# Optimization experiments

Hardware: AMD Instinct MI355X
Metric: run time of the kernel (lower is better)

Reference implementation:

```python
"""Hybrid bidirectional encoder trunk: DEPTH layers of parallel head groups.

Each layer: sandwich-normalised token-mixing sub-layer, then a sandwich-normalised
SwiGLU channel mixer. The token mixer runs three head groups side by side on the
same RMS-normalised input through ONE combined input projection:
  A) FNet Fourier mixing: real part of the orthonormal 2-D DFT over
     (positions, group channels) for 4 channel groups of 64
  B) gMLP spatial gating: u * (W_s v + b) with a dense 128x128 position-mixing
     matrix per head (4 heads of 64) applied within 128-position chunks
  C) grouped-query attention (8 q heads, 2 kv heads, head_dim 64) with per-head
     RMS-normalised q/k and 2-D axial rotary positions (row = t // GRID_W,
     col = t % GRID_W), bidirectional, swept in 128-query blocks
Group outputs are RMS-normalised per group, scaled by a learned gain,
concatenated and mapped by ONE output projection.

Inputs: x (BATCH, SEQ, D_MODEL) float32 plus per-layer parameters stacked on a
leading DEPTH axis. Output: (BATCH, SEQ, D_MODEL).
"""
import jax, jax.numpy as jnp
from jax import lax

D_MODEL = 1024
BATCH = 8
SEQ = 4096
DEPTH = 2

GRID_W = 64
HEAD_DIM = 64
FNET_GROUPS = 4
FNET_WIDTH = FNET_GROUPS * HEAD_DIM
SGU_HEADS = 4
SGU_WIDTH = SGU_HEADS * HEAD_DIM
SGU_CHUNK = 128
N_Q_HEADS = 8
N_KV_HEADS = 2
Q_PER_KV = N_Q_HEADS // N_KV_HEADS
Q_WIDTH = N_Q_HEADS * HEAD_DIM
KV_WIDTH = N_KV_HEADS * HEAD_DIM
Q_BLOCK = 128
ROPE_THETA = 10000.0
ROPE_FREQS = HEAD_DIM // 4
D_MIX = FNET_WIDTH + SGU_WIDTH + Q_WIDTH
D_IN = FNET_WIDTH + 2 * SGU_WIDTH + Q_WIDTH + 2 * KV_WIDTH
D_FF = -(-8 * D_MODEL // (3 * 256)) * 256
EPS = 1e-6


def rmsnorm(x, g):
    xf = x.astype(jnp.float32)
    y = xf * lax.rsqrt(jnp.mean(xf * xf, axis=-1, keepdims=True) + EPS)
    return (y * g.astype(jnp.float32)).astype(x.dtype)


def layernorm(x, g):
    xf = x.astype(jnp.float32)
    mu = jnp.mean(xf, axis=-1, keepdims=True)
    var = jnp.mean(jnp.square(xf - mu), axis=-1, keepdims=True)
    y = (xf - mu) * lax.rsqrt(var + EPS)
    return (y * g.astype(jnp.float32)).astype(x.dtype)


def fourier_mix(h):
    b, s, _ = h.shape
    hg = h.reshape(b, s, FNET_GROUPS, HEAD_DIM).astype(jnp.float32)
    y = jnp.fft.fft2(hg, axes=(1, 3), norm="ortho").real
    return y.reshape(b, s, FNET_WIDTH).astype(h.dtype)


def spatial_gating(z, w_s, b_s, g_v):
    b, s, _ = z.shape
    z = jax.nn.gelu(z)
    u, v = z[..., :SGU_WIDTH], z[..., SGU_WIDTH:]
    v = layernorm(v, g_v)
    v = v.reshape(b, s // SGU_CHUNK, SGU_CHUNK, SGU_HEADS, HEAD_DIM)
    sv = jnp.einsum('hpq,bnqhc->bnphc', w_s.astype(v.dtype), v) + b_s.T[:, :, None].astype(v.dtype)
    return u * sv.reshape(b, s, SGU_WIDTH)


def axial_rope_tables(s, dtype):
    rows = s // GRID_W
    row = jnp.repeat(jnp.arange(rows), GRID_W).astype(jnp.float32)
    col = jnp.tile(jnp.arange(GRID_W), rows).astype(jnp.float32)
    freqs = ROPE_THETA ** (-jnp.arange(ROPE_FREQS, dtype=jnp.float32) / ROPE_FREQS)
    ang_r = row[:, None] * freqs
    ang_c = col[:, None] * freqs
    return (jnp.cos(ang_r).astype(dtype), jnp.sin(ang_r).astype(dtype),
            jnp.cos(ang_c).astype(dtype), jnp.sin(ang_c).astype(dtype))


def rope_half(x, cos, sin):
    x1, x2 = x[..., :ROPE_FREQS], x[..., ROPE_FREQS:]
    c, sn = cos[:, None, :], sin[:, None, :]
    return jnp.concatenate([x1 * c - x2 * sn, x2 * c + x1 * sn], axis=-1)


def apply_axial_rope(x, tabs):
    cos_r, sin_r, cos_c, sin_c = tabs
    half = HEAD_DIM // 2
    return jnp.concatenate([rope_half(x[..., :half], cos_r, sin_r),
                            rope_half(x[..., half:], cos_c, sin_c)], axis=-1)


def gqa_attention(q, k, v, g_q, g_k, tabs):
    b, s, _ = q.shape
    q = rmsnorm(q.reshape(b, s, N_Q_HEADS, HEAD_DIM), g_q)
    k = rmsnorm(k.reshape(b, s, N_KV_HEADS, HEAD_DIM), g_k)
    v = v.reshape(b, s, N_KV_HEADS, HEAD_DIM)
    q = apply_axial_rope(q, tabs)
    k = apply_axial_rope(k, tabs)
    qb = q.reshape(b, s // Q_BLOCK, Q_BLOCK, N_KV_HEADS, Q_PER_KV, HEAD_DIM).transpose(1, 0, 2, 3, 4, 5)
    scale = HEAD_DIM ** -0.5

    def block(qblk):
        sc = jnp.einsum('bqkgd,bskd->bkgqs', qblk, k).astype(jnp.float32) * scale
        p = jax.nn.softmax(sc, axis=-1).astype(v.dtype)
        return jnp.einsum('bkgqs,bskd->bqkgd', p, v)

    o = lax.map(block, qb)
    return o.transpose(1, 0, 2, 3, 4, 5).reshape(b, s, Q_WIDTH)


def hybrid_mixer(h, w_in, sgu_w, sgu_b, sgu_g, g_q, g_k, g_mix, w_out, tabs):
    z = h @ w_in
    o0 = FNET_WIDTH
    o1 = o0 + 2 * SGU_WIDTH
    o2 = o1 + Q_WIDTH
    o3 = o2 + KV_WIDTH
    y_f = fourier_mix(z[..., :o0])
    y_s = spatial_gating(z[..., o0:o1], sgu_w, sgu_b, sgu_g)
    y_a = gqa_attention(z[..., o1:o2], z[..., o2:o3], z[..., o3:], g_q, g_k, tabs)
    a0 = FNET_WIDTH
    a1 = a0 + SGU_WIDTH
    y = jnp.concatenate([rmsnorm(y_f, g_mix[:a0]),
                         rmsnorm(y_s, g_mix[a0:a1]),
                         rmsnorm(y_a, g_mix[a1:])], axis=-1)
    return y @ w_out


def swiglu(h, w_gate, w_up, w_down):
    return (jax.nn.silu(h @ w_gate) * (h @ w_up)) @ w_down


def setup_inputs(seed: int = 0) -> dict:
    key = jax.random.key(seed)
    ks = jax.random.split(key, 17)
    f32 = jnp.float32

    def gain(k, shape):
        return (1.0 + 0.02 * jax.random.normal(k, shape, f32)).astype(f32)

    def dense(k, shape, fan_in):
        return (jax.random.normal(k, shape, f32) * fan_in ** -0.5).astype(f32)

    return {
        "x": jax.random.normal(ks[0], (BATCH, SEQ, D_MODEL), f32),
        "g_pre_mix": gain(ks[1], (DEPTH, D_MODEL)),
        "w_in": dense(ks[2], (DEPTH, D_MODEL, D_IN), D_MODEL),
        "sgu_w": dense(ks[3], (DEPTH, SGU_HEADS, SGU_CHUNK, SGU_CHUNK), SGU_CHUNK),
        "sgu_b": gain(ks[4], (DEPTH, SGU_HEADS, SGU_CHUNK)),
        "sgu_g": gain(ks[5], (DEPTH, SGU_WIDTH)),
        "g_q": gain(ks[6], (DEPTH, HEAD_DIM)),
        "g_k": gain(ks[7], (DEPTH, HEAD_DIM)),
        "g_mix": gain(ks[8], (DEPTH, D_MIX)),
        "w_out": dense(ks[9], (DEPTH, D_MIX, D_MODEL), D_MIX),
        "g_post_mix": gain(ks[10], (DEPTH, D_MODEL)),
        "g_pre_ffn": gain(ks[11], (DEPTH, D_MODEL)),
        "w_gate": dense(ks[12], (DEPTH, D_MODEL, D_FF), D_MODEL),
        "w_up": dense(ks[13], (DEPTH, D_MODEL, D_FF), D_MODEL),
        "w_down": dense(ks[14], (DEPTH, D_FF, D_MODEL), D_FF),
        "g_post_ffn": gain(ks[15], (DEPTH, D_MODEL)),
    }


def reference(x, g_pre_mix, w_in, sgu_w, sgu_b, sgu_g, g_q, g_k, g_mix, w_out,
              g_post_mix, g_pre_ffn, w_gate, w_up, w_down, g_post_ffn):
    tabs = axial_rope_tables(x.shape[1], x.dtype)
    for l in range(DEPTH):
        h = rmsnorm(x, g_pre_mix[l])
        m = hybrid_mixer(h, w_in[l], sgu_w[l], sgu_b[l], sgu_g[l], g_q[l], g_k[l],
                         g_mix[l], w_out[l], tabs)
        x = x + rmsnorm(m, g_post_mix[l])
        h = rmsnorm(x, g_pre_ffn[l])
        f = swiglu(h, w_gate[l], w_up[l], w_down[l])
        x = x + rmsnorm(f, g_post_ffn[l])
    return x
```

## Files before the change

kernel.hip:

```cpp
#include <hip/hip_runtime.h>
#include <hip/hip_cooperative_groups.h>
#include <hip/hip_bf16.h>
#include <cstdio>
#include <cstdint>
#include <cmath>
namespace cg = cooperative_groups;

#define LAS __attribute__((address_space(3)))
#define GAS __attribute__((address_space(1)))
typedef unsigned short bf16_t;
typedef short bf16x8 __attribute__((ext_vector_type(8)));
typedef float f32x4 __attribute__((ext_vector_type(4)));
typedef float f32x2 __attribute__((ext_vector_type(2)));
typedef unsigned u32x4 __attribute__((ext_vector_type(4)));
typedef unsigned u32x2 __attribute__((ext_vector_type(2)));

constexpr int NB = 8, SEQ = 4096, DM = 1024, MTOK = NB * SEQ, DIN = 1536, DFF = 2816, DEPTH = 2;
constexpr int ZP = 1280;
constexpr int ZC_U = 0, ZC_V = 256, ZC_Q = 512, ZC_K = 1024, ZC_VA = 1152;
constexpr int OP = 512;
constexpr float EPS = 1e-6f;
constexpr int NWAVES = 8, NTHR = 512;

constexpr size_t MiB = 1u << 20;
// ... 272 lines not shown
  const unsigned kdst = lds0 + LDS_K + wid * 1024, vdst = lds0 + LDS_V + wid * 1024;
  #define DMA_K(t, slot) glds16(ksrc + (long)(t) * KVBLK * ZP, (unsigned)__builtin_amdgcn_readfirstlane(kdst + (slot)))
  #define DMA_V(t, slot) glds16(vsrc + (long)(t) * KVBLK * ZP, (unsigned)__builtin_amdgcn_readfirstlane(vdst + (slot)))
  const int vb0 = (int)(lds0 + LDS_V) + ((lane >> 4) & 1) * 32 + (lane & 3) * 8 + (4 * hi + ((lane & 15) >> 2)) * 64;
  const char* Kbase = shm + LDS_K; bf16x8 kf[8];
  const lds_cptr shm3 = (lds_cptr)shm; const lds_cptr kp0 = shm3 + LDS_K + hi * 1024 + r32 * 16; const lds_cptr vp0 = shm3 + LDS_V + ((lane >> 4) & 1) * 32 + (lane & 3) * 8 + (4 * hi + ((lane & 15) >> 2)) * 64;
  constexpr int NT = SEQ / KVBLK;
  DMA_K(0, 0); DMA_V(0, 0); DMA_K(1, SLOTB);
  bf16x8 qr[4];
  {
    u32x4 raw[4];
    #pragma unroll
    for (int d0 = 0; d0 < 4; ++d0) raw[d0] = *reinterpret_cast<const u32x4*>(&Qw[(long)r32 * ZP + d0 * 16 + hi * 8]);
    float ss = 0.f;
    #pragma unroll
    for (int d0 = 0; d0 < 4; ++d0)
      #pragma unroll
      for (int e = 0; e < 4; ++e) { const float a = bflo(raw[d0][e]), c = bfhi(raw[d0][e]); ss += a * a + c * c; }
    ss += __shfl_xor(ss, 32);
    const float rinv = 1.0f / sqrtf(ss * (1.0f / 64.0f) + EPS);
    const int pos = q0 + wid * QBLK + r32, prow = pos >> 6, pcol = pos & 63;
    #pragma unroll
    for (int hf = 0; hf < 2; ++hf) {
      const int pp = hf ? pcol : prow;
      u32x4 w1, w2;
      #pragma unroll
      for (int e2 = 0; e2 < 4; ++e2) {
        float o1[2], o2[2];
        #pragma unroll
        for (int s = 0; s < 2; ++s) { const int e = 2 * e2 + s; const int i = 8 * hi + e;
          const float cs = ropec[pp * 16 + i], sn = ropes[pp * 16 + i];
          const unsigned wa = raw[2 * hf][e2], wb = raw[2 * hf + 1][e2];
          const float x1 = (s ? bfhi(wa) : bflo(wa)) * rinv * gq[32 * hf + i], x2 = (s ? bfhi(wb) : bflo(wb)) * rinv * gq[32 * hf + 16 + i];
          o1[s] = (x1 * cs - x2 * sn) * C2; o2[s] = (x2 * cs + x1 * sn) * C2; }
        w1[e2] = cvtpk_s(o1[0], o1[1]); w2[e2] = cvtpk_s(o2[0], o2[1]); }
      qr[2 * hf] = __builtin_bit_cast(bf16x8, w1); qr[2 * hf + 1] = __builtin_bit_cast(bf16x8, w2);
    }
  }
  float mhat = 0.f, l_reg = 0.f; f32x16 o[2]; o[0] = f32x16{}; o[1] = f32x16{}; f32x16 negm = f32x16{}; asm volatile("" : "+v"(negm));
  bool resc = false;
  #define START(P0, P1) do { const float rm = rowmax(P0, P1); resc = false; \
    { const float dl = rm; mhat = fadd_s(mhat, dl); \
      _Pragma("unroll") for (int r = 0; r < 16; ++r) { P0[r] = fsub_s(P0[r], dl); P1[r] = fsub_s(P1[r], dl); } \
      _Pragma("unroll") for (int r = 0; r < 16; ++r) negm[r] = -mhat; asm volatile("" : "+v"(negm)); } \
    _Pragma("unroll") for (int r = 0; r < 16; ++r) P0[r] = __builtin_amdgcn_exp2f(P0[r]); } while (0)
  #define RESC() do { if (resc) { asm volatile("s_waitcnt lgkmcnt(0)" ::: "memory"); \
      _Pragma("unroll") for (int d_ = 0; d_ < 2; ++d_) _Pragma("unroll") for (int r = 0; r < 16; ++r) o[d_][r] *= wsf[crow(r, hi)]; } } while (0)
  f32x16 pA0, pA1, pB0, pB1;
  int sl_prev = 0, sl_cur = 0, sl_next = SLOTB;
  #define ROT() do { sl_prev = sl_cur; sl_cur = sl_next; sl_next = (sl_next == (NSLOT - 1) * SLOTB) ? 0 : sl_next + SLOTB; } while (0)
  DMA_K(2, 2 * SLOTB);
  WAIT_BAR(3);
  qkt(pA0, pA1, Kbase, qr, negm, r32, hi); asm volatile("s_nop 15\n\ts_nop 7" : "+v"(pA0), "+v"(pA1));
  START(pA0, pA1);
  _Pragma("unroll") for (int r = 0; r < 16; ++r) pA1[r] = __builtin_amdgcn_exp2f(pA1[r]);
  WAIT_BAR(0);
  DMA_K(3, 0); DMA_V(1, SLOTB);
  ROT();
  kload8(kf, kp0 + sl_cur);
  WAIT_BAR(2);
  s16x4 vlo[8], vhi[8]; u32x4 pw0, pw1, pw2, pw3;
  #define PKW(P, B) cvtpk_s(P[B], P[B + 1])
  #define PAF(k) __builtin_bit_cast(bf16x8, pw##k)
  #define VFR(i) (bf16x8){vlo[i][0], vlo[i][1], vlo[i][2], vlo[i][3], vhi[i][0], vhi[i][1], vhi[i][2], vhi[i][3]}
  #define PIN(x) asm volatile("" : "+v"(x))
  #define MX3(a, b, c) __builtin_fmaxf(__builtin_fmaxf((a), (b)), (c))
  #define GAPA(MF, A0, A1, A2, A3, W0, W1, PW) do { MF; sacc += A0; sacc += A1; sacc += A2; sacc += A3; PIN(sacc); W0; W1; PIN(PW); SBAR(); } while (0)
  #define EX(v) __builtin_amdgcn_exp2f(v)
  #define GAPB(MF, X, B) do { MF; X[B] = EX(X[B]); X[B + 1] = EX(X[B + 1]); X[B + 2] = EX(X[B + 2]); X[B + 3] = EX(X[B + 3]); PIN(X); SBAR(); } while (0)
  #define VRD(i) do { vlo[i] = vtr(vp_ + (((i) >> 2) * 4096 + ((i) & 3) * 1024)); vhi[i] = vtr(vp_ + (((i) >> 2) * 4096 + ((i) & 3) * 1024 + 512)); } while (0)
  #define KRD(G, j) do { if (G) { kload2(kf, kp0 + sl_next, j); SBAR(); } } while (0)
  #define STEP(C0, C1, P0, P1, t, GK, GV, GL) do { SBAR(); \
    const lds_cptr vp_ = vp0 + sl_prev; \
    VRD(0); SBAR(); float sacc = (P0[0] + P0[1]); \
    GAPA(C0 = __builtin_amdgcn_mfma_f32_32x32x16_bf16(kf[0], qr[0], negm, 0, 0, 0), P0[2], P0[3], P0[4], P0[5],     pw0[0] = PKW(P0, 0), pw0[1] = PKW(P0, 2), pw0); \
    VRD(4); SBAR(); GAPA(C1 = __builtin_amdgcn_mfma_f32_32x32x16_bf16(kf[1], qr[0], negm, 0, 0, 0), P0[6], P0[7], P0[8], P0[9],     pw0[2] = PKW(P0, 4), pw0[3] = PKW(P0, 6), pw0); \
    VRD(1); SBAR(); GAPA(C0 = __builtin_amdgcn_mfma_f32_32x32x16_bf16(kf[2], qr[1], C0, 0, 0, 0),   P0[10], P0[11], P0[12], P0[13], pw1[0] = PKW(P0, 8), pw1[1] = PKW(P0, 10), pw1); \
    VRD(5); SBAR(); GAPA(C1 = __builtin_amdgcn_mfma_f32_32x32x16_bf16(kf[3], qr[1], C1, 0, 0, 0),   P0[14], P0[15], P1[0], P1[1],   pw1[2] = PKW(P0, 12), pw1[3] = PKW(P0, 14), pw1); \
    VRD(2); SBAR(); GAPA(C0 = __builtin_amdgcn_mfma_f32_32x32x16_bf16(kf[4], qr[2], C0, 0, 0, 0),   P1[2], P1[3], P1[4], P1[5],     pw2[0] = PKW(P1, 0), pw2[1] = PKW(P1, 2), pw2); \
    VRD(6); SBAR(); GAPA(C1 = __builtin_amdgcn_mfma_f32_32x32x16_bf16(kf[5], qr[2], C1, 0, 0, 0),   P1[6], P1[7], P1[8], P1[9],     pw2[2] = PKW(P1, 4), pw2[3] = PKW(P1, 6), pw2); \
    VRD(3); SBAR(); GAPA(C0 = __builtin_amdgcn_mfma_f32_32x32x16_bf16(kf[6], qr[3], C0, 0, 0, 0),   P1[10], P1[11], P1[12], P1[13], pw3[0] = PKW(P1, 8), pw3[1] = PKW(P1, 10), pw3); \
    VRD(7); SBAR(); GAPA(C1 = __builtin_amdgcn_mfma_f32_32x32x16_bf16(kf[7], qr[3], C1, 0, 0, 0),   P1[14], P1[15], 0.f, 0.f,       pw3[2] = PKW(P1, 12), pw3[3] = PKW(P1, 14), pw3); \
    l_reg += sacc; \
    if (GK) { DMA_K((t) + 3, sl_cur); } if (GV) { DMA_V((t) + 1, sl_next); } \
    { float a = MX3(C0[0], C0[1], C1[0]), b = MX3(C0[2], C0[3], C1[1]); a = MX3(a, C1[2], C1[3]); \
      _Pragma("unroll") for (int r = 4; r < 16; r += 4) { a = MX3(a, C0[r], C0[r + 1]); b = MX3(b, C0[r + 2], C0[r + 3]); a = MX3(a, C1[r], C1[r + 1]); b = MX3(b, C1[r + 2], C1[r + 3]); } \
      float rm = __builtin_fmaxf(a, b); { auto rr = __builtin_amdgcn_permlane32_swap(__float_as_uint(rm), __float_as_uint(rm), false, false); rm = __builtin_fmaxf(__uint_as_float(rr[0]), __uint_as_float(rr[1])); } \
      resc = false; \
      if (__builtin_expect(__any(rm > (float)THRL), 0)) { const float dl = __builtin_fmaxf(rm, 0.f); mhat += dl; \
        _Pragma("unroll") for (int r = 0; r < 16; ++r) { C0[r] -= dl; C1[r] -= dl; } \
        _Pragma("unroll") for (int r = 0; r < 16; ++r) negm[r] = -mhat; asm volatile("" : "+v"(negm)); \
        const float f = __builtin_amdgcn_exp2f(-dl); l_reg *= f; if (hi == 0) wsf[r32] = f; resc = true; } } \
    SBAR(); \
    GAPB(o[0] = __builtin_amdgcn_mfma_f32_32x32x16_bf16(PAF(0), VFR(0), o[0], 0, 0, 0), C0, 0); \
    GAPB(o[1] = __builtin_amdgcn_mfma_f32_32x32x16_bf16(PAF(0), VFR(4), o[1], 0, 0, 0), C0, 4); \
    KRD(GL, 0); GAPB(o[0] = __builtin_amdgcn_mfma_f32_32x32x16_bf16(PAF(1), VFR(1), o[0], 0, 0, 0), C0, 8); \
    KRD(GL, 1); GAPB(o[1] = __builtin_amdgcn_mfma_f32_32x32x16_bf16(PAF(1), VFR(5), o[1], 0, 0, 0), C0, 12); \
    KRD(GL, 2); GAPB(o[0] = __builtin_amdgcn_mfma_f32_32x32x16_bf16(PAF(2), VFR(2), o[0], 0, 0, 0), C1, 0); \
    KRD(GL, 3); GAPB(o[1] = __builtin_amdgcn_mfma_f32_32x32x16_bf16(PAF(2), VFR(6), o[1], 0, 0, 0), C1, 4); \
    GAPB(o[0] = __builtin_amdgcn_mfma_f32_32x32x16_bf16(PAF(3), VFR(3), o[0], 0, 0, 0), C1, 8); \
    GAPB(o[1] = __builtin_amdgcn_mfma_f32_32x32x16_bf16(PAF(3), VFR(7), o[1], 0, 0, 0), C1, 12); \
    } while (0)
  int t = 1;
  for (; t + 5 < NT; t += 2) {
    STEP(pB0, pB1, pA0, pA1, t, true, true, true);     WAIT_BAR(2); RESC(); ROT();
    STEP(pA0, pA1, pB0, pB1, t + 1, true, true, true); WAIT_BAR(2); RESC(); ROT();
  }
  #define ENDW(tt) do { if ((tt) + 3 < NT) { WAIT_BAR(2); } else if ((tt) + 2 < NT) { WAIT_BAR(1); } else { WAIT_BAR(0); } } while (0)
  for (; t + 1 < NT; t += 2) {
    STEP(pB0, pB1, pA0, pA1, t, (t + 3 < NT), (t + 1 < NT), (t + 1 < NT));         ENDW(t);     RESC(); ROT();
    STEP(pA0, pA1, pB0, pB1, t + 1, (t + 4 < NT), (t + 2 < NT), (t + 2 < NT));     ENDW(t + 1); RESC(); ROT();
  }
  STEP(pB0, pB1, pA0, pA1, NT - 1, false, false, false); RESC();
  { float sacc = pB0[0] + pB0[1]; _Pragma("unroll") for (int r = 2; r < 16; ++r) sacc += pB0[r]; _Pragma("unroll") for (int r = 0; r < 16; ++r) sacc += pB1[r]; l_reg += sacc;
    pw0 = (u32x4){PKW(pB0, 0), PKW(pB0, 2), PKW(pB0, 4), PKW(pB0, 6)}; pw1 = (u32x4){PKW(pB0, 8), PKW(pB0, 10), PKW(pB0, 12), PKW(pB0, 14)}; pw2 = (u32x4){PKW(pB1, 0), PKW(pB1, 2), PKW(pB1, 4), PKW(pB1, 6)}; pw3 = (u32x4){PKW(pB1, 8), PKW(pB1, 10), PKW(pB1, 12), PKW(pB1, 14)};
    SBAR(); pv(o, vb0 + sl_cur, PAF(0), PAF(1), PAF(2), PAF(3)); }
  #undef PKW
  #undef PAF
  #undef VFR
  #undef PIN
  #undef MX3
  #undef GAPA
  #undef GAPB
  #undef EX
  #undef VRD
  #undef KRD
  #undef STEP
  #undef ENDW
  { auto rr = __builtin_amdgcn_permlane32_swap(__float_as_uint(l_reg), __float_as_uint(l_reg), false, false); l_reg = __uint_as_float(rr[0]) + __uint_as_float(rr[1]); }
  if (hi == 0) wsf[32 + r32] = l_reg; asm volatile("s_waitcnt lgkmcnt(0)" ::: "memory");
  float rli[16];
  #pragma unroll
  for (int r = 0; r < 16; ++r) rli[r] = __builtin_amdgcn_rcpf(wsf[32 + crow(r, hi)]);
  bf16* Ow = O + (rowbase + q0 + wid * QBLK) * OP + h * 64;
  { bf16* stg = (bf16*)(shm + LDS_OST) + wid * 2048;
    #pragma unroll
    for (int r = 0; r < 16; ++r) { const int orow = crow(r, hi);
      #pragma unroll
      for (int d0 = 0; d0 < 2; ++d0) stg[orow * 64 + d0 * 32 + r32] = __float2bfloat16(o[d0][r] * rli[r]); }
    asm volatile("s_waitcnt lgkmcnt(0)" ::: "memory");
    #pragma unroll
    for (int i = 0; i < 4; ++i) { const int row = i * 8 + (lane >> 3), ch = lane & 7; const u32x4 v = *(const u32x4*)(stg + row * 64 + ch * 8); *(u32x4*)(Ow + (long)row * OP + ch * 8) = v; } }
  asm volatile("s_waitcnt lgkmcnt(0)\n\ts_barrier" ::: "memory");
  #undef DMA_K
  #undef DMA_V
  #undef START
  #undef RESC
  #undef ROT
}
#undef SBAR
#undef WAIT_BAR
}

constexpr int RING_BYTES = 131072, LDS_BYTES = 147456;
static_assert(attn_body::LDS_BYTES <= RING_BYTES, "attention scratch");

struct Args { const float* in[16]; float* out; unsigned char* ws; };
enum { I_X = 0, I_GPRE, I_WIN, I_SW, I_SB, I_SG, I_GQ, I_GK, I_GMIX, I_WOUT, I_GPOSTM, I_GPREF, I_WG, I_WU, I_WD, I_GPOSTF };

__device__ __forceinline__ void transpose_item(const float* W, int ldw, int k0, int n0, bf16_t* WT, int ldt, int drow0, LAS float* scr, int lane) {
#pragma unroll 8
    for (int i = 0; i < 32; ++i) { const int kk = 2 * i + (lane >> 5); scr[kk * 33 + (lane & 31)] = W[(size_t)(k0 + kk) * ldw + n0 + (lane & 31)]; }
    asm volatile("s_waitcnt lgkmcnt(0)" ::: "memory");
    const int c = lane & 7;
#pragma unroll
    for (int j = 0; j < 4; ++j) { const int n = (lane >> 3) + 8 * j; const LAS float* s = scr + (8 * c) * 33 + n;
        u32x4 o; o.x = pk2(s[0 * 33], s[1 * 33]); o.y = pk2(s[2 * 33], s[3 * 33]); o.z = pk2(s[4 * 33], s[5 * 33]); o.w = pk2(s[6 * 33], s[7 * 33]);
        *(u32x4*)(WT + (size_t)(drow0 + n) * ldt + k0 + 8 * c) = o; }
    asm volatile("s_waitcnt lgkmcnt(0)" ::: "memory");
}

__device__ __forceinline__ void resnorm_row(const bf16_t* mrow, const float* base, float* out, const float* gpost, const float* gnext, bf16_t* xn, int lane) {
    f32x4 xv[4]; float mv[4][4]; float ss = 0.f;
#pragma unroll
    for (int j = 0; j < 4; ++j) { const u32x2 w = *(const u32x2*)(mrow + 256 * j + 4 * lane); xv[j] = *(const f32x4*)(base + 256 * j + 4 * lane);
        mv[j][0] = bflo(w.x); mv[j][1] = bfhi(w.x); mv[j][2] = bflo(w.y); mv[j][3] = bfhi(w.y);
        ss += (mv[j][0] * mv[j][0] + mv[j][1] * mv[j][1]) + (mv[j][2] * mv[j][2] + mv[j][3] * mv[j][3]); }
    const float r1 = 1.0f / sqrtf(wave_sum(ss) * (1.0f / 1024.0f) + EPS); float s2 = 0.f;
#pragma unroll
    for (int j = 0; j < 4; ++j) { const f32x4 g = *(const f32x4*)(gpost + 256 * j + 4 * lane);
#pragma unroll
        for (int e = 0; e < 4; ++e) { xv[j][e] += mv[j][e] * r1 * g[e]; s2 += xv[j][e] * xv[j][e]; }
        *(f32x4*)(out + 256 * j + 4 * lane) = xv[j]; }
    if (xn) { const float r2 = 1.0f / sqrtf(wave_sum(s2) * (1.0f / 1024.0f) + EPS);
#pragma unroll
        for (int j = 0; j < 4; ++j) { const f32x4 g = *(const f32x4*)(gnext + 256 * j + 4 * lane);
            u32x2 w; w.x = pk2(xv[j][0] * r2 * g[0], xv[j][1] * r2 * g[1]); w.y = pk2(xv[j][2] * r2 * g[2], xv[j][3] * r2 * g[3]);
            *(u32x2*)(xn + 256 * j + 4 * lane) = w; } }
}

__device__ __forceinline__ void sgu_unit(int unit, const bf16_t* Z, const float* Ws, const float* bs, const float* gv, const float* gmix, bf16_t* Y, LAS unsigned char* lds, int tid) {
    const int lane = tid & 63, w = __builtin_amdgcn_readfirstlane(tid >> 6), fr = lane & 15, fq = lane >> 4;
    const int row0 = unit * 128;
    constexpr int VTP = 272;
    LAS unsigned char* VT = lds; LAS float* SS = (LAS float*)(lds + 256 * VTP);
    {
        const int r = tid >> 2, qd = tid & 3;
        const bf16_t* vp = Z + (size_t)(row0 + r) * ZP + ZC_V + 64 * qd;
        u32x4 raw[8]; float s = 0.f;
#pragma unroll
        for (int j = 0; j < 8; ++j) { raw[j] = *(const u32x4*)(vp + 8 * j);
#pragma unroll
            for (int e = 0; e < 4; ++e) s += bflo(raw[j][e]) + bfhi(raw[j][e]); }
        s += __shfl_xor(s, 1); s += __shfl_xor(s, 2);
        const float mu = s * (1.0f / 256.0f); float q = 0.f;
#pragma unroll
        for (int j = 0; j < 8; ++j)
#pragma unroll
            for (int e = 0; e < 4; ++e) { const float a = bflo(raw[j][e]) - mu, b = bfhi(raw[j][e]) - mu; q += a * a + b * b; }
        q += __shfl_xor(q, 1); q += __shfl_xor(q, 2);
        const float rstd = 1.0f / sqrtf(q * (1.0f / 256.0f) + EPS);
#pragma unroll
        for (int j = 0; j < 8; ++j)
#pragma unroll
            for (int e = 0; e < 4; ++e) { const int c = 64 * qd + 8 * j + 2 * e;
                const float a = (bflo(raw[j][e]) - mu) * rstd * gv[c], b = (bfhi(raw[j][e]) - mu) * rstd * gv[c + 1];
                *(LAS bf16_t*)(VT + c * VTP + r * 2) = (bf16_t)f2bf(a); *(LAS bf16_t*)(VT + (c + 1) * VTP + r * 2) = (bf16_t)f2bf(b); }
    }
    __syncthreads();
    const int h = w >> 1, cbase = 64 * h + 32 * (w & 1);
    bf16x8 bfr[2][4];
#pragma unroll
    for (int n = 0; n < 2; ++n)
#pragma unroll
        for (int kk = 0; kk < 4; ++kk) bfr[n][kk] = *(const LAS bf16x8*)(VT + (cbase + 16 * n + fr) * VTP + (32 * kk + 8 * fq) * 2);
    f32x4 acc[8][2];
    const float* Wh = Ws + (size_t)h * 128 * 128;
#pragma unroll
    for (int m = 0; m < 8; ++m) {
        acc[m][0] = (f32x4){0.f, 0.f, 0.f, 0.f}; acc[m][1] = (f32x4){0.f, 0.f, 0.f, 0.f};
#pragma unroll
        for (int kk = 0; kk < 4; ++kk) {
            const float* ap = Wh + (size_t)(16 * m + fr) * 128 + 32 * kk + 8 * fq;
            const f32x4 a0 = *(const f32x4*)ap, a1 = *(const f32x4*)(ap + 4);
            u32x4 aw; aw.x = pk2(a0[0], a0[1]); aw.y = pk2(a0[2], a0[3]); aw.z = pk2(a1[0], a1[1]); aw.w = pk2(a1[2], a1[3]);
            const bf16x8 af = __builtin_bit_cast(bf16x8, aw);
            acc[m][0] = __builtin_amdgcn_mfma_f32_16x16x32_bf16(bfr[0][kk], af, acc[m][0], 0, 0, 0);
            acc[m][1] = __builtin_amdgcn_mfma_f32_16x16x32_bf16(bfr[1][kk], af, acc[m][1], 0, 0, 0);
        }
    }
#pragma unroll
    for (int m = 0; m < 8; ++m) { const int p = 16 * m + fr; const float bias = bs[h * 128 + p]; float ss = 0.f;
#pragma unroll
        for (int n = 0; n < 2; ++n) { const int c = cbase + 16 * n + 4 * fq; const u32x2 uw = *(const u32x2*)(Z + (size_t)(row0 + p) * ZP + ZC_U + c);
            f32x4 v = acc[m][n]; v[0] = (v[0] + bias) * bflo(uw.x); v[1] = (v[1] + bias) * bfhi(uw.x); v[2] = (v[2] + bias) * bflo(uw.y); v[3] = (v[3] + bias) * bfhi(uw.y);
            acc[m][n] = v; ss += (v[0] * v[0] + v[1] * v[1]) + (v[2] * v[2] + v[3] * v[3]); }
        ss += __shfl_xor(ss, 16); ss += __shfl_xor(ss, 32);
        if (fq == 0) SS[w * 128 + p] = ss; }
    __syncthreads();
#pragma unroll
    for (int m = 0; m < 8; ++m) { const int p = 16 * m + fr; float tot = 0.f;
#pragma unroll
        for (int ww = 0; ww < 8; ++ww) tot += SS[ww * 128 + p];
        const float rr = 1.0f / sqrtf(tot * (1.0f / 256.0f) + EPS);
#pragma unroll
        for (int n = 0; n < 2; ++n) { const int c = cbase + 16 * n + 4 * fq; const f32x4 g = *(const f32x4*)(gmix + 256 + c); const f32x4 v = acc[m][n];
            u32x2 ow; ow.x = pk2(v[0] * rr * g[0], v[1] * rr * g[1]); ow.y = pk2(v[2] * rr * g[2], v[3] * rr * g[3]);
            *(u32x2*)(Y + (size_t)(row0 + p) * DM + 256 + c) = ow; } }
    __syncthreads();
}

__global__ void __launch_bounds__(NTHR, 2) hybrid_fwd(Args args) {
    extern __shared__ __attribute__((aligned(16))) unsigned char lds_raw[];
    cg::grid_group grid = cg::this_grid();
    LAS unsigned char* lds = (LAS unsigned char*)lds_raw;
    const int tid = threadIdx.x, lane = tid & 63, wave = __builtin_amdgcn_readfirstlane(tid >> 6);
    const int G = gridDim.x; const int bx = blockIdx.x; const int vcu = (G % 8 == 0) ? (bx % 8) * (G / 8) + bx / 8 : bx;
    const int gw = vcu * NWAVES + wave, NGW = G * NWAVES;
    unsigned char* ws = args.ws;
    float* ropec = (float*)(ws + WS_CTL); float* ropes = ropec + 1024;
    bf16_t* XN = (bf16_t*)(ws + WS_XN); bf16_t* MB = (bf16_t*)(ws + WS_MB); float* PP = (float*)(ws + WS_MB);
    bf16_t* HB = (bf16_t*)(ws + WS_H); bf16_t* Zm = (bf16_t*)(ws + WS_Z); bf16_t* ZFt = (bf16_t*)(ws + WS_ZF); bf16_t* OB = (bf16_t*)(ws + WS_O); bf16_t* Y = (bf16_t*)(ws + WS_Y);
    bf16_t* DFTM = (bf16_t*)(ws + WS_DFT);
    const float* x_in = args.in[I_X]; float* out = args.out;

    {
        LAS float* scr = (LAS float*)(lds + wave * 16384);
        constexpr int IT_IN = 16 * 40, IT_OUT = 16 * 32, IT_G = 16 * 88, IT_D = 44 * 32, IT_L = IT_IN + IT_OUT + 2 * IT_G + IT_D;
        for (int it = gw; it < DEPTH * IT_L; it += NGW) {
            const int l = it / IT_L; int r = it % IT_L; unsigned char* wl = ws + WS_W + (size_t)l * WL_SIZE;
            if (r < IT_IN) { const int kb = r / 40, nb = r % 40; transpose_item(args.in[I_WIN] + (size_t)l * DM * DIN, DIN, 64 * kb, 256 + 32 * nb, (bf16_t*)(wl + WL_IN), DM, 32 * nb, scr, lane); continue; } r -= IT_IN;
            if (r < IT_OUT) { const int kb = r / 32, nb = r % 32; transpose_item(args.in[I_WOUT] + (size_t)l * DM * DM, DM, 64 * kb, 32 * nb, (bf16_t*)(wl + WL_OUT), DM, 32 * nb, scr, lane); continue; } r -= IT_OUT;
            if (r < 2 * IT_G) { const int up = r >= IT_G; if (up) r -= IT_G; const int kb = r / 88, nb = r % 88; const int n0 = 32 * nb;
                transpose_item(args.in[up ? I_WU : I_WG] + (size_t)l * DM * DFF, DFF, 64 * kb, n0, (bf16_t*)(wl + WL_GU), DM, 256 * (n0 >> 7) + (n0 & 127) + (up ? 128 : 0), scr, lane); continue; } r -= 2 * IT_G;
            { const int kb = r / 32, nb = r % 32; transpose_item(args.in[I_WD] + (size_t)l * DFF * DM, DM, 64 * kb, 32 * nb, (bf16_t*)(wl + WL_DN), DFF, 32 * nb, scr, lane); }
        }
        {
            float sn64, cs64; sincospif((float)lane * (1.0f / 32.0f), &sn64, &cs64);
            for (int it = gw; it < DEPTH * 4096; it += NGW) {
                const int l = it >> 12, k = (it & 4095) >> 2, g = it & 3;
                const float wv = args.in[I_WIN][(size_t)l * DM * DIN + (size_t)k * DIN + 64 * g + lane];
                float ac = 0.f, as = 0.f;
#pragma unroll 8
                for (int c = 0; c < 64; ++c) { const float wc = __shfl(wv, c); const int idx = (c * lane) & 63; ac += wc * __shfl(cs64, idx); as += wc * __shfl(sn64, idx); }
                bf16_t* wf = (bf16_t*)(ws + WS_W + (size_t)l * WL_SIZE + WL_F);
                wf[(size_t)(64 * g + lane) * DM + k] = (bf16_t)f2bf(ac); wf[(size_t)(256 + 64 * g + lane) * DM + k] = (bf16_t)f2bf(as);
            }
        }
        if (bx == 0) { for (int i = tid; i < 1024; i += NTHR) { const int p = i >> 4, j = i & 15; const float fr_ = powf(10000.0f, -(float)j / 16.0f); const float ang = (float)p * fr_; ropec[i] = cosf(ang); ropes[i] = sinf(ang); } }
        { int lane_ = lane; asm volatile("" : "+v"(lane_)); const int lane = lane_;
        for (int m = gw; m < MTOK; m += NGW) {
            const float* xr = x_in + (size_t)m * DM; f32x4 v[4]; float ss = 0.f;
#pragma unroll
            for (int j = 0; j < 4; ++j) { v[j] = *(const f32x4*)(xr + 256 * j + 4 * lane); ss += (v[j][0] * v[j][0] + v[j][1] * v[j][1]) + (v[j][2] * v[j][2] + v[j][3] * v[j][3]); }
            const float r = 1.0f / sqrtf(wave_sum(ss) * (1.0f / 1024.0f) + EPS);
#pragma unroll
            for (int j = 0; j < 4; ++j) { const f32x4 g = *(const f32x4*)(args.in[I_GPRE] + 256 * j + 4 * lane);
                u32x2 w; w.x = pk2(v[j][0] * r * g[0], v[j][1] * r * g[1]); w.y = pk2(v[j][2] * r * g[2], v[j][3] * r * g[3]);
                *(u32x2*)(XN + (size_t)m * DM + 256 * j + 4 * lane) = w; }
        } }
        __syncthreads();
        {
            LAS unsigned* tab = (LAS unsigned*)lds;
            for (int j = tid; j < 4096; j += NTHR) { float s, c; sincospif((float)j * (1.0f / 2048.0f), &s, &c); tab[j] = f2bf(c) | (f2bf(-s) << 16); }
            __syncthreads();
            for (int it = vcu * NTHR + tid; it < 4096 * 512; it += G * NTHR) { const int k = it >> 9, n0 = (it & 511) * 8;
                unsigned t[8];
#pragma unroll
                for (int e = 0; e < 8; ++e) t[e] = tab[(k * (n0 + e)) & 4095];
                u32x4 cw, sw;
                cw.x = (t[0] & 0xffffu) | (t[1] << 16); cw.y = (t[2] & 0xffffu) | (t[3] << 16); cw.z = (t[4] & 0xffffu) | (t[5] << 16); cw.w = (t[6] & 0xffffu) | (t[7] << 16);
                sw.x = (t[0] >> 16) | (t[1] & 0xffff0000u); sw.y = (t[2] >> 16) | (t[3] & 0xffff0000u); sw.z = (t[4] >> 16) | (t[5] & 0xffff0000u); sw.w = (t[6] >> 16) | (t[7] & 0xffff0000u);
                *(u32x4*)(DFTM + (size_t)k * 4096 + n0) = cw; *(u32x4*)(DFTM + (size_t)4096 * 4096 + (size_t)k * 4096 + n0) = sw; }
            __syncthreads();
        }
    }
    grid.sync();

#pragma unroll 1
    for (int l = 0; l < DEPTH; ++l) {
        unsigned char* wl = ws + WS_W + (size_t)l * WL_SIZE;
        const float* gmix = args.in[I_GMIX] + l * 1024;
        {
            pg8::Gemm g{XN, (const bf16_t*)(wl + WL_IN), DM, DM, DM}; pg8::StaticOrder S; S.init(MTOK, 1280, G, bx);
            pg8::EpiBf16<1> E{Zm, ZP};
            pg8::gemm_phase<pg8::EpiBf16<1>, pg8::StaticOrder, true>(lds, g, S, E);
        }
        {
            pg8::Gemm g{(const bf16_t*)(wl + WL_F), XN, DM, DM, DM}; pg8::StaticOrder S; S.init(512, MTOK, G, G - 1 - bx);
            pg8::EpiBf16<0> E{ZFt, MTOK};
            pg8::gemm_phase<pg8::EpiBf16<0>, pg8::StaticOrder, true>(lds, g, S, E);
        }
        grid.sync();
        {
            const float* gk = args.in[I_GK] + l * 64;
            { int lane_ = lane; asm volatile("" : "+v"(lane_)); const int lane = lane_;
            for (int m = gw; m < MTOK; m += NGW) {
                const int hh = lane >> 5, j = lane & 31, t = j >> 4, i = j & 15;
                bf16_t* kp = Zm + (size_t)m * ZP + ZC_K + hh * 64 + 32 * t + i;
                const float a = bflo((unsigned)kp[0]), b = bflo((unsigned)kp[16]);
                float ss = a * a + b * b;
#pragma unroll
                for (int o = 1; o < 32; o <<= 1) ss += __shfl_xor(ss, o);
                const float r = 1.0f / sqrtf(ss * (1.0f / 64.0f) + EPS);
                const int pos = m & (SEQ - 1), pp = t ? (pos & 63) : (pos >> 6);
                const float cs = ropec[pp * 16 + i], sn = ropes[pp * 16 + i];
                const float x1 = a * r * gk[32 * t + i], x2 = b * r * gk[32 * t + 16 + i];
                kp[0] = (bf16_t)f2bf(x1 * cs - x2 * sn); kp[16] = (bf16_t)f2bf(x2 * cs + x1 * sn);
            } }
            int tid_ = tid; asm volatile("" : "+v"(tid_));
            for (int u = vcu; u < MTOK / 128; u += G)
                sgu_unit(u, Zm, args.in[I_SW] + (size_t)l * 4 * 128 * 128, args.in[I_SB] + l * 512, args.in[I_SG] + l * 256, gmix, Y, lds, tid_);
            for (int u = vcu; u < 256; u += G) {
                const int part = u >> 7, b = (u >> 4) & 7, mt = u & 15;
                pg8::Gemm g{DFTM + (size_t)part * 4096 * 4096, ZFt + (size_t)part * 256 * MTOK + (size_t)b * SEQ, 4096, MTOK, 4096};
                pg8::OneUnit S{mt, 0, 1};
                pg8::EpiF32 E{PP + (size_t)part * MTOK * 256 + (size_t)b * SEQ * 256, 256, 1.0f / 512.0f};
                pg8::gemm_phase<pg8::EpiF32, pg8::OneUnit, false>(lds, g, S, E);
            }
        }
        grid.sync();
        {
            const float* gq = args.in[I_GQ] + l * 64;
            for (int idx = vcu; idx < 1024; idx += G) {
                const int x = (idx & 255) >> 5, j = idx & 31, i = idx >> 8, lu = i * 32 + j, pair = 2 * x + (lu >> 6), wi = lu & 63;
                const int b = pair >> 1, kvh = pair & 1, h = kvh * 4 + (wi >> 4), qb = wi & 15;
                attn_body::attn_unit<8>(b, h, qb, (const attn_body::bf16*)Zm, (attn_body::bf16*)OB, gq, ropec, ropes, (char*)lds_raw);
            }
        }
        grid.sync();
        { int lane_ = lane; asm volatile("" : "+v"(lane_)); const int lane = lane_;
        for (int m = gw; m < MTOK; m += NGW) {
            { const f32x4 p0 = *(const f32x4*)(PP + (size_t)m * 256 + 4 * lane), p1 = *(const f32x4*)(PP + (size_t)MTOK * 256 + (size_t)m * 256 + 4 * lane);
              const f32x4 y = p0 + p1; const float ss = wave_sum((y[0] * y[0] + y[1] * y[1]) + (y[2] * y[2] + y[3] * y[3]));
              const float r = 1.0f / sqrtf(ss * (1.0f / 256.0f) + EPS); const f32x4 g = *(const f32x4*)(gmix + 4 * lane);
              u32x2 w; w.x = pk2(y[0] * r * g[0], y[1] * r * g[1]); w.y = pk2(y[2] * r * g[2], y[3] * r * g[3]);
              *(u32x2*)(Y + (size_t)m * DM + 4 * lane) = w; }
            { const u32x4 ow = *(const u32x4*)(OB + (size_t)m * OP + 8 * lane); float v[8];
#pragma unroll
              for (int e = 0; e < 4; ++e) { v[2 * e] = bflo(ow[e]); v[2 * e + 1] = bfhi(ow[e]); }
              float ss = 0.f;
#pragma unroll
              for (int e = 0; e < 8; ++e) ss += v[e] * v[e];
              const float r = 1.0f / sqrtf(wave_sum(ss) * (1.0f / 512.0f) + EPS);
              const f32x4 g0 = *(const f32x4*)(gmix + 512 + 8 * lane), g1 = *(const f32x4*)(gmix + 512 + 8 * lane + 4);
              u32x4 w; w.x = pk2(v[0] * r * g0[0], v[1] * r * g0[1]); w.y = pk2(v[2] * r * g0[2], v[3] * r * g0[3]); w.z = pk2(v[4] * r * g1[0], v[5] * r * g1[1]); w.w = pk2(v[6] * r * g1[2], v[7] * r * g1[3]);
              *(u32x4*)(Y + (size_t)m * DM + 512 + 8 * lane) = w; }
        } }
        grid.sync();
        {
            pg8::Gemm g{Y, (const bf16_t*)(wl + WL_OUT), DM, DM, DM}; pg8::StaticOrder S; S.init(MTOK, DM, G, bx);
            pg8::EpiBf16<0> E{MB, DM};
            pg8::gemm_phase<pg8::EpiBf16<0>, pg8::StaticOrder, true>(lds, g, S, E);
        }
        grid.sync();
        { int lane_ = lane; asm volatile("" : "+v"(lane_));
        for (int m = gw; m < MTOK; m += NGW)
            resnorm_row(MB + (size_t)m * DM, (l == 0 ? x_in : out) + (size_t)m * DM, out + (size_t)m * DM, args.in[I_GPOSTM] + l * DM, args.in[I_GPREF] + l * DM, XN + (size_t)m * DM, lane_); }
        grid.sync();
        {
            pg8::Gemm g{XN, (const bf16_t*)(wl + WL_GU), DM, DM, DM}; pg8::StaticOrder S; S.init(MTOK, 2 * DFF, G, bx);
            pg8::EpiSwiglu E{HB, DFF};
            pg8::gemm_phase<pg8::EpiSwiglu, pg8::StaticOrder, true>(lds, g, S, E);
        }
        grid.sync();
        {
            pg8::Gemm g{HB, (const bf16_t*)(wl + WL_DN), DFF, DFF, DFF}; pg8::StaticOrder S; S.init(MTOK, DM, G, bx);
            pg8::EpiBf16<0> E{MB, DM};
            pg8::gemm_phase<pg8::EpiBf16<0>, pg8::StaticOrder, true>(lds, g, S, E);
        }
        grid.sync();
        {
            const bool more = (l + 1 < DEPTH);
            int lane_ = lane; asm volatile("" : "+v"(lane_));
            for (int m = gw; m < MTOK; m += NGW)
                resnorm_row(MB + (size_t)m * DM, out + (size_t)m * DM, out + (size_t)m * DM, args.in[I_GPOSTF] + l * DM, more ? args.in[I_GPRE] + (l + 1) * DM : nullptr, more ? XN + (size_t)m * DM : nullptr, lane_);
            if (more) grid.sync();
        }
    }
}

extern "C" void kernel_launch(void* const* d_in, const int* in_sizes, int n_in, void* d_out, int out_size, void* d_ws, size_t ws_size, hipStream_t stream) {
    static int grid = 0;
    if (grid == 0) {
        if (n_in != 16 || in_sizes[0] != MTOK * DM || out_size != MTOK * DM || ws_size < WS_END) { fprintf(stderr, "kernel_launch: unexpected shapes (n_in %d, in0 %d, out %d, ws %zu)\n", n_in, n_in > 0 ? in_sizes[0] : -1, out_size, ws_size); grid = -1; return; }
        int dev = 0, cus = 0, per_cu = 0;
        hipGetDevice(&dev); hipDeviceGetAttribute(&cus, hipDeviceAttributeMultiprocessorCount, dev);
        hipFuncSetAttribute((const void*)hybrid_fwd, hipFuncAttributeMaxDynamicSharedMemorySize, LDS_BYTES);
        hipOccupancyMaxActiveBlocksPerMultiprocessor(&per_cu, (const void*)hybrid_fwd, NTHR, LDS_BYTES);
        if (per_cu < 1) { fprintf(stderr, "kernel_launch: occupancy query reports %d blocks per CU\n", per_cu); per_cu = 1; }
        (void)hipGetLastError();
        grid = cus * (per_cu > 1 ? 1 : per_cu);
    }
    if (grid < 0) return;
    Args a{};
    for (int i = 0; i < 16; ++i) a.in[i] = (const float*)d_in[i];
    a.out = (float*)d_out; a.ws = (unsigned char*)d_ws;
    void* kargs[] = {&a};
    hipError_t e = hipLaunchCooperativeKernel((const void*)hybrid_fwd, dim3(grid), dim3(NTHR), kargs, LDS_BYTES, stream);
    if (e != hipSuccess) fprintf(stderr, "cooperative launch failed: %s (grid %d)\n", hipGetErrorString(e), grid);
}
```

Measured before the change: 3.136 ms.

## Replace cooperative grid syncs with hierarchical per-XCD atomic barrier

Adds a two-level software grid barrier. Blocks first arrive on a per-XCD counter, then one block per XCD arrives on a top-level counter, with generation counters, sleep-based spinning and a timeout escape. All grid.sync calls inside the layer loop are replaced with this barrier, while the first sync after weight preparation keeps the cooperative grid sync. The intent is to cut cross-die atomic traffic and barrier latency across the many phase boundaries. The risks are memory-ordering subtleties and the timeout path silently breaking synchronisation.

```diff
diff --git a/kernel.hip b/kernel.hip
--- a/kernel.hip
+++ b/kernel.hip
@@ -448,7 +448,70 @@
 #undef WAIT_BAR
 }
 
-constexpr int RING_BYTES = 131072, LDS_BYTES = 147456;
+
+#define XB_TMO      128
+#define XB_XCNT(j)  (256  + 64 * (j))
+#define XB_XSUB(j)  (1280 + 64 * (j))
+#define XB_XGEN(j)  (2304 + 64 * (j))
+#define XB_TOP      3328
+#define XB_TOPGEN   3392
+#define XCD_BAR_WORDS 3456
+#define XB_SPIN_CAP (1u << 18)
+__device__ __forceinline__ unsigned xb_ld(unsigned* p)              { return __hip_atomic_load(p, __ATOMIC_RELAXED, __HIP_MEMORY_SCOPE_AGENT); }
+__device__ __forceinline__ unsigned xb_add(unsigned* p, unsigned v) { return __hip_atomic_fetch_add(p, v, __ATOMIC_RELAXED, __HIP_MEMORY_SCOPE_AGENT); }
+__device__ __forceinline__ unsigned xb_xcc_id() { return (unsigned)__builtin_amdgcn_s_getreg((3 << 11) | 20) & 0xFu; }
+#define XB_SPIN(cond, bar) do { unsigned _sp = 0; while (cond) { __builtin_amdgcn_s_sleep(1); \
+    if ((++_sp & 255u) == 0u) { if (xb_ld(&(bar)[XB_TMO])) break; if (_sp > XB_SPIN_CAP) { atomicAdd(&(bar)[XB_TMO], 1u); break; } } } } while (0)
+struct XcdBarrier { unsigned* bar; unsigned x; volatile LAS unsigned* st; };
+__device__ __forceinline__ XcdBarrier xcd_barrier_post(unsigned* bar, volatile LAS unsigned* st) {
+    XcdBarrier b; b.bar = bar; b.x = xb_xcc_id(); b.st = st;
+    if (threadIdx.x == 0) (void)xb_add(&bar[XB_XCNT(b.x)], 1u);
+    return b;
+}
+__device__ __forceinline__ void xcd_barrier_complete(unsigned* bar, unsigned x, unsigned& nloc, unsigned& nx) {
+    const unsigned G = gridDim.x * gridDim.y * gridDim.z;
+    unsigned sum, cnt, mine, sp = 0u;
+    for (;;) {
+        sum = 0u; cnt = 0u; mine = 0u;
+#pragma unroll
+        for (unsigned j = 0; j < 16; ++j) { const unsigned c = xb_ld(&bar[XB_XCNT(j)]); sum += c; cnt += (c > 0u) ? 1u : 0u; mine = (j == x) ? c : mine; }
+        if (sum == G) break;
+        __builtin_amdgcn_s_sleep(1);
+        if ((++sp & 255u) == 0u) { if (xb_ld(&bar[XB_TMO])) break; if (sp > XB_SPIN_CAP) { atomicAdd(&bar[XB_TMO], 1u); break; } }
+    }
+    nloc = mine > 0u ? mine : 1u; nx = cnt > 0u ? cnt : 1u;
+}
+__device__ __forceinline__ void xcd_barrier(const XcdBarrier& b) {
+    asm volatile("s_waitcnt vmcnt(0)" ::: "memory");
+    __syncthreads();
+    if (threadIdx.x == 0) {
+        unsigned* bar = b.bar;
+        __builtin_amdgcn_s_waitcnt(0);
+        unsigned nloc = b.st[0], nx = b.st[1];
+        if (nloc == 0u) { xcd_barrier_complete(bar, b.x, nloc, nx); b.st[0] = nloc; b.st[1] = nx; }
+        const unsigned old = xb_add(&bar[XB_XSUB(b.x)], 1u);
+        const unsigned gen = old / nloc;
+        if (old + 1u == (gen + 1u) * nloc) {
+            __builtin_amdgcn_fence(__ATOMIC_RELEASE, "agent");
+            asm volatile("s_waitcnt vmcnt(0)" ::: "memory");
+            const unsigned og = xb_add(&bar[XB_TOP], 1u);
+            const unsigned tg = og / nx;
+            if (og + 1u == (tg + 1u) * nx) xb_add(&bar[XB_TOPGEN], 1u);
+            else XB_SPIN(xb_ld(&bar[XB_TOPGEN]) == tg, bar);
+            __builtin_amdgcn_fence(__ATOMIC_ACQUIRE, "agent");
+            xb_add(&bar[XB_XGEN(b.x)], 1u);
+            asm volatile("s_waitcnt vmcnt(0)" ::: "memory");
+        } else {
+            XB_SPIN(xb_ld(&bar[XB_XGEN(b.x)]) == gen, bar);
+            __builtin_amdgcn_fence(__ATOMIC_ACQUIRE, "agent");
+            asm volatile("s_waitcnt vmcnt(0)" ::: "memory");
+        }
+    }
+    __syncthreads();
+}
+
+constexpr int RING_BYTES = 131072, MISC_OFF = RING_BYTES + 320, LDS_BYTES = 147456;
+constexpr size_t WS_BAR = 65536;
 static_assert(attn_body::LDS_BYTES <= RING_BYTES, "attention scratch");
 
 struct Args { const float* in[16]; float* out; unsigned char* ws; };
@@ -570,6 +633,10 @@
     bf16_t* DFTM = (bf16_t*)(ws + WS_DFT);
     const float* x_in = args.in[I_X]; float* out = args.out;
 
+    unsigned* barw = (unsigned*)(ws + WS_BAR);
+    volatile LAS unsigned* MISC = (volatile LAS unsigned*)(lds + MISC_OFF);
+    if (bx == 0) for (int i = tid; i < XCD_BAR_WORDS; i += NTHR) __hip_atomic_store(barw + i, 0u, __ATOMIC_RELAXED, __HIP_MEMORY_SCOPE_AGENT);
+    if (tid < 2) MISC[tid] = 0u;
     {
         LAS float* scr = (LAS float*)(lds + wave * 16384);
         constexpr int IT_IN = 16 * 40, IT_OUT = 16 * 32, IT_G = 16 * 88, IT_D = 44 * 32, IT_L = IT_IN + IT_OUT + 2 * IT_G + IT_D;
@@ -622,6 +689,8 @@
         }
     }
     grid.sync();
+    const XcdBarrier xbar = xcd_barrier_post(barw, MISC);
+#define GSYNC() xcd_barrier(xbar)
 
 #pragma unroll 1
     for (int l = 0; l < DEPTH; ++l) {
@@ -637,7 +706,7 @@
             pg8::EpiBf16<0> E{ZFt, MTOK};
             pg8::gemm_phase<pg8::EpiBf16<0>, pg8::StaticOrder, true>(lds, g, S, E);
         }
-        grid.sync();
+        GSYNC();
         {
             const float* gk = args.in[I_GK] + l * 64;
             { int lane_ = lane; asm volatile("" : "+v"(lane_)); const int lane = lane_;
@@ -665,7 +734,7 @@
                 pg8::gemm_phase<pg8::EpiF32, pg8::OneUnit, false>(lds, g, S, E);
             }
         }
-        grid.sync();
+        GSYNC();
         {
             const float* gq = args.in[I_GQ] + l * 64;
             for (int idx = vcu; idx < 1024; idx += G) {
@@ -674,7 +743,7 @@
                 attn_body::attn_unit<8>(b, h, qb, (const attn_body::bf16*)Zm, (attn_body::bf16*)OB, gq, ropec, ropes, (char*)lds_raw);
             }
         }
-        grid.sync();
+        GSYNC();
         { int lane_ = lane; asm volatile("" : "+v"(lane_)); const int lane = lane_;
         for (int m = gw; m < MTOK; m += NGW) {
             { const f32x4 p0 = *(const f32x4*)(PP + (size_t)m * 256 + 4 * lane), p1 = *(const f32x4*)(PP + (size_t)MTOK * 256 + (size_t)m * 256 + 4 * lane);
@@ -693,35 +762,35 @@
               u32x4 w; w.x = pk2(v[0] * r * g0[0], v[1] * r * g0[1]); w.y = pk2(v[2] * r * g0[2], v[3] * r * g0[3]); w.z = pk2(v[4] * r * g1[0], v[5] * r * g1[1]); w.w = pk2(v[6] * r * g1[2], v[7] * r * g1[3]);
               *(u32x4*)(Y + (size_t)m * DM + 512 + 8 * lane) = w; }
         } }
-        grid.sync();
+        GSYNC();
         {
             pg8::Gemm g{Y, (const bf16_t*)(wl + WL_OUT), DM, DM, DM}; pg8::StaticOrder S; S.init(MTOK, DM, G, bx);
             pg8::EpiBf16<0> E{MB, DM};
             pg8::gemm_phase<pg8::EpiBf16<0>, pg8::StaticOrder, true>(lds, g, S, E);
         }
-        grid.sync();
+        GSYNC();
         { int lane_ = lane; asm volatile("" : "+v"(lane_));
         for (int m = gw; m < MTOK; m += NGW)
             resnorm_row(MB + (size_t)m * DM, (l == 0 ? x_in : out) + (size_t)m * DM, out + (size_t)m * DM, args.in[I_GPOSTM] + l * DM, args.in[I_GPREF] + l * DM, XN + (size_t)m * DM, lane_); }
-        grid.sync();
+        GSYNC();
         {
             pg8::Gemm g{XN, (const bf16_t*)(wl + WL_GU), DM, DM, DM}; pg8::StaticOrder S; S.init(MTOK, 2 * DFF, G, bx);
             pg8::EpiSwiglu E{HB, DFF};
             pg8::gemm_phase<pg8::EpiSwiglu, pg8::StaticOrder, true>(lds, g, S, E);
         }
-        grid.sync();
+        GSYNC();
         {
             pg8::Gemm g{HB, (const bf16_t*)(wl + WL_DN), DFF, DFF, DFF}; pg8::StaticOrder S; S.init(MTOK, DM, G, bx);
             pg8::EpiBf16<0> E{MB, DM};
             pg8::gemm_phase<pg8::EpiBf16<0>, pg8::StaticOrder, true>(lds, g, S, E);
         }
-        grid.sync();
+        GSYNC();
         {
             const bool more = (l + 1 < DEPTH);
             int lane_ = lane; asm volatile("" : "+v"(lane_));
             for (int m = gw; m < MTOK; m += NGW)
                 resnorm_row(MB + (size_t)m * DM, out + (size_t)m * DM, out + (size_t)m * DM, args.in[I_GPOSTF] + l * DM, more ? args.in[I_GPRE] + (l + 1) * DM : nullptr, more ? XN + (size_t)m * DM : nullptr, lane_);
-            if (more) grid.sync();
+            if (more) GSYNC();
         }
     }
 }
```

Result: faster. 2.788 ms (-11.1%).
